# Optimization experiments

Hardware: AMD Instinct MI355X
Metric: run time of the kernel (lower is better)

Reference implementation:

```python
import jax, jax.numpy as jnp
from jax import lax

D_MODEL = 1024
BATCH = 32
SEQ = 256
DEPTH = 2
DEC_BATCH = 2
DEC_SEQ = 2048
PAST_LEN = 512

GRID_W = 64
EPS = 1e-6
N_BRANCH = 3
D_RNN = 1024
LRU_HEADS = 8
LRU_BLOCK = D_RNN // LRU_HEADS
LRU_CONV_W = 4
LRU_C = 8.0
N_HEADS = 8
N_KV_HEADS = 2
KV_GROUPS = N_HEADS // N_KV_HEADS
HEAD_DIM = 128
D_ATTN = N_HEADS * HEAD_DIM
D_KV = N_KV_HEADS * HEAD_DIM
WINDOW = 128
BLOCK_Q = 128
ROPE_BASE = 10000.0
NEG_INF = -1e30
D_POOL = 1024
POOL_WINDOWS = (2, 4, 8, 16)
POOL_GROUP = D_POOL // len(POOL_WINDOWS)
D_IN = D_RNN + D_ATTN + 2 * D_KV + D_POOL + N_BRANCH * D_MODEL
D_FF = 2816
FFN_CONV_W = 3


def rmsnorm(x, g):
    xf = x.astype(jnp.float32)
    xf = xf * lax.rsqrt(jnp.mean(xf * xf, axis=-1, keepdims=True) + EPS)
    return xf.astype(x.dtype) * g


def dwconv(x, w, b, pad_left):
    T = x.shape[1]
    width = w.shape[0]
    xp = jnp.pad(x, ((0, 0), (pad_left, width - 1 - pad_left), (0, 0)))
    y = xp[:, 0:T] * w[0]
    for k in range(1, width):
        y = y + xp[:, k:k + T] * w[k]
    return y + b


def linear_scan(a, b, h0):
    b = b.at[:, 0].add(a[:, 0] * h0)

    def combine(left, right):
        a_l, b_l = left
        a_r, b_r = right
        return a_l * a_r, a_r * b_l + b_r

    _, h = lax.associative_scan(combine, (a, b), axis=1)
    return h


def rglru_direction(x, wa, ba, wx, bx, lam, h0):
    B, T, _ = x.shape
    xb = x.reshape(B, T, LRU_HEADS, LRU_BLOCK)
    r = jax.nn.sigmoid(jnp.einsum('bthi,hij->bthj', xb, wa).reshape(B, T, D_RNN) + ba)
    i = jax.nn.sigmoid(jnp.einsum('bthi,hij->bthj', xb, wx).reshape(B, T, D_RNN) + bx)
    log_a = -LRU_C * r * jax.nn.softplus(-lam)
    a = jnp.exp(log_a)
    b = jnp.sqrt(-jnp.expm1(2.0 * log_a)) * (i * x)
    return linear_scan(a, b, h0)


def rglru_bidir(x, p, h0):
    xf = x.astype(jnp.float32)
    h0 = h0.astype(jnp.float32)
    hf = rglru_direction(xf, p['lru_wa'][0], p['lru_ba'][0], p['lru_wx'][0], p['lru_bx'][0],
                         p['lru_lambda'][0], h0[:, 0])
    hb = jnp.flip(rglru_direction(jnp.flip(xf, 1), p['lru_wa'][1], p['lru_ba'][1], p['lru_wx'][1],
                                  p['lru_bx'][1], p['lru_lambda'][1], h0[:, 1]), 1)
    final = jnp.stack([hf[:, -1], hb[:, 0]], axis=1)
    return (hf + hb).astype(x.dtype), final.astype(x.dtype)


def rope_half(x, pos):
    nf = x.shape[-1] // 2
    freqs = ROPE_BASE ** (-jnp.arange(nf, dtype=jnp.float32) / nf)
    ang = pos.astype(jnp.float32)[:, None] * freqs[None, :]
    cos = jnp.cos(ang)[None, :, None, :]
    sin = jnp.sin(ang)[None, :, None, :]
    xf = x.astype(jnp.float32)
    x1, x2 = xf[..., :nf], xf[..., nf:]
    return jnp.concatenate([x1 * cos - x2 * sin, x1 * sin + x2 * cos], axis=-1)


def axial_rope(x):
    T = x.shape[1]
    rows = T // GRID_W
    row, col = jnp.meshgrid(jnp.arange(rows), jnp.arange(GRID_W), indexing='ij')
    half = x.shape[-1] // 2
    out = jnp.concatenate([rope_half(x[..., :half], row.reshape(-1)),
                           rope_half(x[..., half:], col.reshape(-1))], axis=-1)
    return out.astype(x.dtype)


def sink_logits(sink, B):
    return jnp.broadcast_to(sink.astype(jnp.float32).reshape(1, N_KV_HEADS, KV_GROUPS, 1, 1),
                            (B, N_KV_HEADS, KV_GROUPS, BLOCK_Q, 1))


def attn_context(q, k, v, sink):
    B, S = q.shape[:2]
    scale = HEAD_DIM ** -0.5
    sink_b = sink_logits(sink, B)

    def block(j):
        qj = lax.dynamic_slice_in_dim(q, j * BLOCK_Q, BLOCK_Q, axis=1)
        qj = qj.reshape(B, BLOCK_Q, N_KV_HEADS, KV_GROUPS, HEAD_DIM)
        s = jnp.einsum('bqkgd,bckd->bkgqc', qj, k).astype(jnp.float32) * scale
        pr = jax.nn.softmax(jnp.concatenate([s, sink_b], axis=-1), axis=-1)[..., :S]
        o = jnp.einsum('bkgqc,bckd->bqkgd', pr.astype(v.dtype), v)
        return o.reshape(B, BLOCK_Q, D_ATTN)

    out = lax.map(block, jnp.arange(S // BLOCK_Q))
    return jnp.transpose(out, (1, 0, 2, 3)).reshape(B, S, D_ATTN)


def attn_latent(q, k, v, kc, vc, sink):
    B, T = q.shape[:2]
    Lc = kc.shape[1]
    span = BLOCK_Q + 2 * WINDOW
    scale = HEAD_DIM ** -0.5
    kp = jnp.pad(k, ((0, 0), (WINDOW, WINDOW), (0, 0), (0, 0)))
    vp = jnp.pad(v, ((0, 0), (WINDOW, WINDOW), (0, 0), (0, 0)))
    sink_b = sink_logits(sink, B)

    def block(j):
        start = j * BLOCK_Q
        qj = lax.dynamic_slice_in_dim(q, start, BLOCK_Q, axis=1)
        qj = qj.reshape(B, BLOCK_Q, N_KV_HEADS, KV_GROUPS, HEAD_DIM)
        kj = lax.dynamic_slice_in_dim(kp, start, span, axis=1)
        vj = lax.dynamic_slice_in_dim(vp, start, span, axis=1)
        qpos = start + jnp.arange(BLOCK_Q)
        kpos = start - WINDOW + jnp.arange(span)
        valid = ((jnp.abs(qpos[:, None] - kpos[None, :]) <= WINDOW)
                 & (kpos >= 0)[None, :] & (kpos < T)[None, :])
        s_w = jnp.einsum('bqkgd,bwkd->bkgqw', qj, kj).astype(jnp.float32) * scale
        s_w = jnp.where(valid, s_w, NEG_INF)
        s_c = jnp.einsum('bqkgd,bckd->bkgqc', qj, kc).astype(jnp.float32) * scale
        pr = jax.nn.softmax(jnp.concatenate([s_w, s_c, sink_b], axis=-1), axis=-1)
        o = (jnp.einsum('bkgqw,bwkd->bqkgd', pr[..., :span].astype(vj.dtype), vj)
             + jnp.einsum('bkgqc,bckd->bqkgd', pr[..., span:span + Lc].astype(vc.dtype), vc))
        return o.reshape(B, BLOCK_Q, D_ATTN)

    out = lax.map(block, jnp.arange(T // BLOCK_Q))
    return jnp.transpose(out, (1, 0, 2, 3)).reshape(B, T, D_ATTN)


def multiscale_pool(x, w, scale):
    B, T, _ = x.shape
    xf = x.astype(jnp.float32)
    csum = jnp.concatenate([jnp.zeros((B, 1, D_POOL), jnp.float32), jnp.cumsum(xf, axis=1)], axis=1)
    t = jnp.arange(T)
    parts = []
    for gi, win in enumerate(POOL_WINDOWS):
        c0, c1 = gi * POOL_GROUP, (gi + 1) * POOL_GROUP
        lo = jnp.clip(t - win // 2, 0, T)
        hi = jnp.clip(t + win // 2, 0, T)
        cnt = (hi - lo).astype(jnp.float32)[None, :, None]
        mean = (csum[:, hi, c0:c1] - csum[:, lo, c0:c1]) / cnt
        parts.append(mean - xf[..., c0:c1])
    pooled = jnp.stack(parts, axis=2).astype(x.dtype)
    y = jnp.einsum('btgi,gij->btgj', pooled, w).reshape(B, T, D_POOL)
    return y * scale


def trunk_layer(x, mod, p, ctx_k, ctx_v, ctx_h):
    latent = ctx_k is not None
    B, T, _ = x.shape
    shift1, scale1, gate1, shift2, scale2, gate2 = jnp.split(mod, 6, axis=-1)
    h = rmsnorm(x, p['norm1']) * (1.0 + scale1) + shift1
    proj = h @ p['w_in']
    s0 = D_RNN
    s1 = s0 + D_ATTN
    s2 = s1 + D_KV
    s3 = s2 + D_KV
    s4 = s3 + D_POOL
    xa, q, k, v, xc, g = (proj[..., :s0], proj[..., s0:s1], proj[..., s1:s2],
                          proj[..., s2:s3], proj[..., s3:s4], proj[..., s4:])
    xa = dwconv(xa, p['lru_conv'], p['lru_conv_b'], LRU_CONV_W // 2)
    h0 = ctx_h if latent else jnp.zeros((B, 2, D_RNN), x.dtype)
    ya, h_final = rglru_bidir(xa, p, h0)
    q = q.reshape(B, T, N_HEADS, HEAD_DIM)
    k = k.reshape(B, T, N_KV_HEADS, HEAD_DIM)
    v = v.reshape(B, T, N_KV_HEADS, HEAD_DIM)
    if latent:
        yb = attn_latent(axial_rope(q), axial_rope(k), v, ctx_k, ctx_v, p['attn_sink'])
    else:
        yb = attn_context(q, k, v, p['attn_sink'])
    yc = multiscale_pool(xc, p['pool_w'], p['pool_scale'])
    gates = jax.nn.sigmoid(g + p['b_gate']).reshape(B, T, N_BRANCH, D_MODEL)
    merged = (gates[:, :, 0] * (ya @ p['w_branch'][0])
              + gates[:, :, 1] * (yb @ p['w_branch'][1])
              + gates[:, :, 2] * (yc @ p['w_branch'][2]))
    x = x + gate1 * (merged @ p['w_out'])
    h2 = rmsnorm(x, p['norm2']) * (1.0 + scale2) + shift2
    up = h2 @ p['ffn_up']
    gff = dwconv(up[..., :D_FF], p['ffn_conv'], p['ffn_conv_b'], FFN_CONV_W // 2)
    x = x + gate2 * ((jax.nn.gelu(gff) * up[..., D_FF:]) @ p['ffn_down'])
    return x, k, v, h_final


def setup_inputs(seed: int = 0) -> dict:
    key = jax.random.key(seed)
    ks = iter(jax.random.split(key, 32))

    def nrm(shape, s):
        return jax.random.normal(next(ks), shape, jnp.float32) * s

    u = jax.random.uniform(next(ks), (DEPTH, 2, D_RNN), jnp.float32, minval=0.9, maxval=0.999)
    a0 = u ** (1.0 / LRU_C)
    lru_lambda = jnp.log(a0) - jnp.log1p(-a0)
    return {
        'x_prompt': nrm((BATCH, SEQ, D_MODEL), 1.0),
        'x_sample': nrm((DEC_BATCH, DEC_SEQ, D_MODEL), 1.0),
        'cache_k': nrm((DEC_BATCH, DEPTH, PAST_LEN, N_KV_HEADS, HEAD_DIM), 1.0),
        'cache_v': nrm((DEC_BATCH, DEPTH, PAST_LEN, N_KV_HEADS, HEAD_DIM), 1.0),
        'state_lru': nrm((DEC_BATCH, DEPTH, 2, D_RNN), 0.5),
        'c': nrm((DEC_BATCH, D_MODEL), 1.0),
        'c_ctx': nrm((D_MODEL,), 1.0),
        'w_ada': nrm((DEPTH, D_MODEL, 6 * D_MODEL), 0.5 * D_MODEL ** -0.5),
        'b_ada': nrm((DEPTH, 6 * D_MODEL), 0.02),
        'norm1': 1.0 + nrm((DEPTH, D_MODEL), 0.05),
        'norm2': 1.0 + nrm((DEPTH, D_MODEL), 0.05),
        'w_in': nrm((DEPTH, D_MODEL, D_IN), D_MODEL ** -0.5),
        'b_gate': nrm((DEPTH, N_BRANCH * D_MODEL), 0.1),
        'lru_conv': nrm((DEPTH, LRU_CONV_W, D_RNN), LRU_CONV_W ** -0.5),
        'lru_conv_b': nrm((DEPTH, D_RNN), 0.02),
        'lru_wa': nrm((DEPTH, 2, LRU_HEADS, LRU_BLOCK, LRU_BLOCK), LRU_BLOCK ** -0.5),
        'lru_ba': nrm((DEPTH, 2, D_RNN), 0.1),
        'lru_wx': nrm((DEPTH, 2, LRU_HEADS, LRU_BLOCK, LRU_BLOCK), LRU_BLOCK ** -0.5),
        'lru_bx': nrm((DEPTH, 2, D_RNN), 0.1),
        'lru_lambda': lru_lambda,
        'attn_sink': nrm((DEPTH, N_HEADS), 0.5),
        'pool_w': nrm((DEPTH, len(POOL_WINDOWS), POOL_GROUP, POOL_GROUP), POOL_GROUP ** -0.5),
        'pool_scale': 1.0 + nrm((DEPTH, D_POOL), 0.05),
        'w_branch': nrm((DEPTH, N_BRANCH, D_MODEL, D_MODEL), D_MODEL ** -0.5),
        'w_out': nrm((DEPTH, D_MODEL, D_MODEL), D_MODEL ** -0.5),
        'ffn_up': nrm((DEPTH, D_MODEL, 2 * D_FF), D_MODEL ** -0.5),
        'ffn_conv': nrm((DEPTH, FFN_CONV_W, D_FF), FFN_CONV_W ** -0.5),
        'ffn_conv_b': nrm((DEPTH, D_FF), 0.02),
        'ffn_down': nrm((DEPTH, D_FF, D_MODEL), D_FF ** -0.5),
        'final_norm': 1.0 + nrm((D_MODEL,), 0.05),
    }


def reference(x_prompt, x_sample, cache_k, cache_v, state_lru, c, c_ctx, w_ada, b_ada, norm1, norm2,
              w_in, b_gate, lru_conv, lru_conv_b, lru_wa, lru_ba, lru_wx, lru_bx, lru_lambda, attn_sink,
# ... rest of the reference not shown
```

## Files before the change

kernel.hip:

```cpp
#include <hip/hip_runtime.h>
#include <hip/hip_cooperative_groups.h>
#include <cstdio>
namespace cg = cooperative_groups;

#define LAS __attribute__((address_space(3)))
typedef unsigned short bf16_t;
typedef short bf16x8 __attribute__((ext_vector_type(8)));
typedef float f32x4 __attribute__((ext_vector_type(4)));
typedef unsigned u32x4 __attribute__((ext_vector_type(4)));
typedef unsigned u32x2 __attribute__((ext_vector_type(2)));
typedef short bf16x4 __attribute__((ext_vector_type(4)));

constexpr int MROWS = 12288, MCTX = 8192;
constexpr size_t S24 = (size_t)MROWS * 1024 * 2;
constexpr size_t OFF_WIN = 0;
constexpr size_t OFF_WBR = OFF_WIN + (size_t)6656 * 1024 * 2;
constexpr size_t OFF_WOUT = OFF_WBR + (size_t)3 * 1024 * 1024 * 2;
constexpr size_t OFF_WUP = OFF_WOUT + (size_t)1024 * 1024 * 2;
constexpr size_t OFF_WDN = OFF_WUP + (size_t)5632 * 1024 * 2;
constexpr size_t OFF_GW = OFF_WDN + (size_t)1024 * 2816 * 2;
constexpr size_t OFF_PW = OFF_GW + (size_t)2 * 8 * 256 * 128 * 2;
constexpr size_t OFF_MOD = OFF_PW + (size_t)4 * 256 * 256 * 2;
constexpr size_t OFF_CK = OFF_MOD + (size_t)2 * 3 * 6144 * 4;
constexpr size_t OFF_CV = OFF_CK + (size_t)2 * 2 * 512 * 256 * 2;
// ... 226 lines not shown
    __device__ __forceinline__ void operator()(const f32x4 (&acc)[2][2][4][2], const Unit& u, int wr, int wc, int fr, int fq) const {
        const int c0 = u.pn * 256 + wc * 32 + 4 * fq;
#pragma unroll
        for (int ai = 0; ai < 2; ++ai) { if (ai == 1 && u.m192 && wr == 1) continue;
#pragma unroll
            for (int m = 0; m < 4; ++m) {
                const unsigned ro = (unsigned)(u.row0 + wr * 64 + fr + ai * 128 + m * 16) * 1024u + (unsigned)c0;
                uint2 gp[4]; f32x4 tv[4];
#pragma unroll
                for (int g = 0; g < 4; ++g) { const unsigned o = ro + (g >> 1) * 128 + (g & 1) * 16;
                    gp[g] = *(const uint2*)(gt + o); tv[g] = (f32x4){0.f, 0.f, 0.f, 0.f}; if (j != 0) tv[g] = *(const f32x4*)(tmp + o); }
#pragma unroll
                for (int g = 0; g < 4; ++g) { const unsigned o = ro + (g >> 1) * 128 + (g & 1) * 16;
                    const f32x4 v = acc[ai][g >> 1][m][g & 1];
                    f32x4 r = tv[g];
                    r[0] += v[0] * bf2f((unsigned short)(gp[g].x & 0xffff)); r[1] += v[1] * bf2f((unsigned short)(gp[g].x >> 16));
                    r[2] += v[2] * bf2f((unsigned short)(gp[g].y & 0xffff)); r[3] += v[3] * bf2f((unsigned short)(gp[g].y >> 16));
                    if (j != 2) *(f32x4*)(tmp + o) = r;
                    else { uint2 pk; pk.x = pack2(r[0], r[1]); pk.y = pack2(r[2], r[3]); *(uint2*)(mg + o) = pk; } }
            } }
    }
};
struct EpiMerge {
    bf16_t* gt; const float* bgate; float* tmp; bf16_t* mg;
    __device__ __forceinline__ void operator()(const f32x4 (&acc)[2][2][4][2], const Unit& u, int wr, int wc, int fr, int fq) const {
        const int j = u.z >> 1;
        if ((u.z & 1) == 0) { EpiGate E{gt, bgate + j * 1024}; E(acc, u, wr, wc, fr, fq); }
        else if (j == 0) { EpiBranch<0> E{gt, tmp, mg}; E(acc, u, wr, wc, fr, fq); }
        else if (j == 1) { EpiBranch<1> E{gt, tmp, mg}; E(acc, u, wr, wc, fr, fq); }
        else { EpiBranch<2> E{gt, tmp, mg}; E(acc, u, wr, wc, fr, fq); }
    }
};
struct EpiRes {
    float* x; const float* mod; int goff;
    __device__ __forceinline__ void operator()(const f32x4 (&acc)[2][2][4][2], const Unit& u, int wr, int wc, int fr, int fq) const {
        const int c0 = u.pn * 256 + wc * 32 + 4 * fq;
        const int sg0 = seq_group(u.row0), sg1 = seq_group(u.row0 + (u.m192 ? 191 : 255));
        if (sg0 == sg1) {
            const float* gsrc = mod + sg0 * 6144 + goff;
            f32x4 gg[4];
#pragma unroll
            for (int g = 0; g < 4; ++g) gg[g] = *(const f32x4*)(gsrc + c0 + (g >> 1) * 128 + (g & 1) * 16);
#pragma unroll
            for (int ai = 0; ai < 2; ++ai) { if (ai == 1 && u.m192 && wr == 1) continue;
#pragma unroll
                for (int mp = 0; mp < 2; ++mp) {
                    const unsigned ro = (unsigned)(u.row0 + wr * 64 + fr + ai * 128 + mp * 32) * 1024u + (unsigned)c0;
                    f32x4 xv[8];
#pragma unroll
                    for (int k = 0; k < 8; ++k) { const int g = k & 3; xv[k] = *(const f32x4*)(x + (ro + (k >> 2) * 16384 + (g >> 1) * 128 + (g & 1) * 16)); }
#pragma unroll
                    for (int k = 0; k < 8; ++k) { const int g = k & 3, m = mp * 2 + (k >> 2); *(f32x4*)(x + (ro + (k >> 2) * 16384 + (g >> 1) * 128 + (g & 1) * 16)) = xv[k] + gg[g] * acc[ai][g >> 1][m][g & 1]; }
                } }
        } else {
#pragma unroll
            for (int ai = 0; ai < 2; ++ai) { if (ai == 1 && u.m192 && wr == 1) continue;
#pragma unroll
                for (int m = 0; m < 4; ++m) {
                    const int row = u.row0 + wr * 64 + fr + ai * 128 + m * 16;
                    const float* gsrc = mod + seq_group(row) * 6144 + goff + c0;
                    const unsigned ro = (unsigned)row * 1024u + (unsigned)c0;
                    f32x4 xv[4], gv[4];
#pragma unroll
                    for (int g = 0; g < 4; ++g) { xv[g] = *(const f32x4*)(x + (ro + (g >> 1) * 128 + (g & 1) * 16)); gv[g] = *(const f32x4*)(gsrc + (g >> 1) * 128 + (g & 1) * 16); }
#pragma unroll
                    for (int g = 0; g < 4; ++g) *(f32x4*)(x + (ro + (g >> 1) * 128 + (g & 1) * 16)) = xv[g] + gv[g] * acc[ai][g >> 1][m][g & 1];
                } }
        }
    }
};
struct EpiBf {
    bf16_t* dst; int ld;
    __device__ __forceinline__ void operator()(const f32x4 (&acc)[2][2][4][2], const Unit& u, int wr, int wc, int fr, int fq) const {
        EPI_LOOP_BEGIN
            const int col = u.pn * 256 + cl;
            uint2 pk; pk.x = pack2(v[0], v[1]); pk.y = pack2(v[2], v[3]);
            *(uint2*)(dst + (size_t)row * ld + col) = pk;
        EPI_LOOP_END
    }
};
struct EpiPool {
    bf16_t* dst; const float* scale;
    __device__ __forceinline__ void operator()(const f32x4 (&acc)[2][2][4][2], const Unit& u, int wr, int wc, int fr, int fq) const {
        const int c0 = u.pn * 256 + wc * 32 + 4 * fq;
        f32x4 sc[4];
#pragma unroll
        for (int g = 0; g < 4; ++g) sc[g] = *(const f32x4*)(scale + c0 + (g >> 1) * 128 + (g & 1) * 16);
#pragma unroll
        for (int ai = 0; ai < 2; ++ai)
#pragma unroll
            for (int m = 0; m < 4; ++m) { const int row = u.pm * 256 + wr * 64 + fr + ai * 128 + m * 16;
#pragma unroll
                for (int g = 0; g < 4; ++g) { const f32x4 v = acc[ai][g >> 1][m][g & 1] * sc[g];
                    uint2 pk; pk.x = pack2(v[0], v[1]); pk.y = pack2(v[2], v[3]);
                    *(uint2*)(dst + (size_t)row * 1024 + c0 + (g >> 1) * 128 + (g & 1) * 16) = pk; } }
    }
};
// ... 15 lines not shown
}
__device__ __noinline__ void convert_weights_(const float* p0, const float* p1, const float* p2, const float* p3, const float* p4, const float* p5, const float* p6, const float* p7, unsigned char* pws,
                                              int l, LAS unsigned char* lds, int t_begin, int t_end, int first, int stride) {
    const WPtrs P{p0, p1, p2, p3, p4, p5, p6, p7, pws};
    LAS bf16_t* sm = (LAS bf16_t*)lds;
    const int tid = otid();
    const int kk0 = tid >> 4, n4 = (tid & 15) * 4, nn = tid >> 3, ck = tid & 7;
    int t = t_begin + first;
    if (t >= t_end) return;
    TileDesc d = weight_tile(P, l, t);
    f32x4 v0 = *(const f32x4*)(d.src + (size_t)(d.k0 + kk0) * d.lds_ + d.n0 + n4), v1 = *(const f32x4*)(d.src + (size_t)(d.k0 + kk0 + 32) * d.lds_ + d.n0 + n4);
    for (;;) {
        __syncthreads();
#pragma unroll
        for (int e = 0; e < 4; ++e) { sm[(n4 + e) * 72 + kk0] = f2bf(v0[e]); sm[(n4 + e) * 72 + kk0 + 32] = f2bf(v1[e]); }
        __syncthreads();
        const TileDesc cur = d; const int tn = t + stride; const bool more = tn < t_end;
        if (more) { d = weight_tile(P, l, tn); v0 = *(const f32x4*)(d.src + (size_t)(d.k0 + kk0) * d.lds_ + d.n0 + n4); v1 = *(const f32x4*)(d.src + (size_t)(d.k0 + kk0 + 32) * d.lds_ + d.n0 + n4); }
        const u32x4 o = *(const LAS u32x4*)(sm + nn * 72 + ck * 8);
        const int nrow = cur.perm ? swap45(cur.n0 + nn) : (cur.n0 + nn);
        *(u32x4*)(cur.dst + (size_t)nrow * cur.ldd + cur.k0 + ck * 8) = o;
        if (!more) break;
        t = tn;
    }
    __syncthreads();
}

__device__ __forceinline__ void convert_weights(const Params& P, int l, LAS unsigned char* lds, int t_begin, int t_end, int first, int stride) {
    convert_weights_(P.w_in, P.w_branch, P.lru_wa, P.lru_wx, P.pool_w, P.w_out, P.ffn_up, P.ffn_down, P.ws, l, lds, t_begin, t_end, first, stride);
}

__device__ void phase0(const Params& P, LAS unsigned char* lds) {
    const int tid = otid(), G = gridDim.x, c = blockIdx.x;
    { const size_t n4 = (size_t)MROWS * 1024 / 4, nc4 = (size_t)MCTX * 1024 / 4;
      for (size_t i = (size_t)c * 512 + tid; i < n4; i += (size_t)G * 512) {
          const float4 v = i < nc4 ? ((const float4*)P.x_prompt)[i] : ((const float4*)P.x_sample)[i - nc4];
          ((float4*)P.out)[i] = v; } }
    { bf16_t* ck = (bf16_t*)(P.ws + OFF_CK); bf16_t* cv = (bf16_t*)(P.ws + OFF_CV);
      for (int i = c * 512 + tid; i < 2 * 2 * 512 * 256; i += G * 512) {
          const int e = i & 255, t = (i >> 8) & 511, b = (i >> 17) & 1, l = i >> 18;
          const size_t si = ((size_t)((b * 2 + l) * 512 + t)) * 256 + e;
          ck[i] = f2bf(P.cache_k[si]); cv[i] = f2bf(P.cache_v[si]); } }
    { float* rc = (float*)(P.ws + OFF_ROPE); float* rs = rc + 2048;
      for (int i = c * 512 + tid; i < 2048; i += G * 512) {
          const int pos = i >> 5, k = i & 31; const float fr = powf(10000.0f, -(float)k / 32.0f); const float ang = (float)pos * fr;
          rc[i] = cosf(ang); rs[i] = sinf(ang); } }
    { LAS float* sv = (LAS float*)lds;
      LAS float* red = sv + 3072;
      __syncthreads();
      for (int i = tid; i < 3072; i += 512) { const int s = i >> 10, k = i & 1023; const float x = s == 0 ? P.c_ctx[k] : P.c[(s - 1) * 1024 + k]; sv[i] = x / (1.0f + expf(-x)); }
      __syncthreads();
      float* mod = (float*)(P.ws + OFF_MOD);
      for (int it = c; it < 384; it += G) {
          const int l = it / 192, cg_ = it % 192, cl = tid & 31, kg = tid >> 5, col = cg_ * 32 + cl;
          const float* w = P.w_ada + (size_t)l * 1024 * 6144 + col;
          float a0 = 0.f, a1 = 0.f, a2 = 0.f;
#pragma unroll 16
          for (int k = kg * 64; k < kg * 64 + 64; ++k) { const float wv = w[(size_t)k * 6144]; a0 += sv[k] * wv; a1 += sv[1024 + k] * wv; a2 += sv[2048 + k] * wv; }
          red[(kg * 3 + 0) * 32 + cl] = a0; red[(kg * 3 + 1) * 32 + cl] = a1; red[(kg * 3 + 2) * 32 + cl] = a2;
          __syncthreads();
          if (tid < 96) { const int s = tid >> 5, cc = tid & 31; float sum = 0.f;
#pragma unroll
              for (int g = 0; g < 16; ++g) sum += red[(g * 3 + s) * 32 + cc];
              mod[(size_t)(l * 3 + s) * 6144 + cg_ * 32 + cc] = sum + P.b_ada[l * 6144 + cg_ * 32 + cc]; }
          __syncthreads();
      } }
}

__device__ void norm_phase(const float* __restrict__ X, const float* __restrict__ gw, const float* __restrict__ mod, int shift_off, int scale_off, bf16_t* __restrict__ H) {
    const int tid = otid(); const int lane = tid & 63, wv = blockIdx.x * 8 + (tid >> 6), nw = gridDim.x * 8;
    for (int row = wv; row < MROWS; row += nw) {
        const float* md = mod + seq_group(row) * 6144;
        f32x4 v[4]; float ss = 0.f;
#pragma unroll
        for (int i = 0; i < 4; ++i) { v[i] = *(const f32x4*)(X + (size_t)row * 1024 + i * 256 + lane * 4); ss += v[i][0] * v[i][0] + v[i][1] * v[i][1] + v[i][2] * v[i][2] + v[i][3] * v[i][3]; }
#pragma unroll
        for (int o = 32; o >= 1; o >>= 1) ss += __shfl_xor(ss, o);
        const float rstd = rsqrtf(ss * (1.0f / 1024.0f) + 1e-6f);
#pragma unroll
        for (int i = 0; i < 4; ++i) { const int col = i * 256 + lane * 4;
            const f32x4 g = *(const f32x4*)(gw + col), sc = *(const f32x4*)(md + scale_off + col), sh = *(const f32x4*)(md + shift_off + col);
            f32x4 h;
#pragma unroll
            for (int e = 0; e < 4; ++e) h[e] = v[i][e] * rstd * g[e] * (1.0f + sc[e]) + sh[e];
            uint2 pk; pk.x = pack2(h[0], h[1]); pk.y = pack2(h[2], h[3]);
            *(uint2*)(H + (size_t)row * 1024 + col) = pk; }
    }
}
__device__ void final_norm_phase(float* X, const float* __restrict__ gw) {
    const int tid = otid(); const int lane = tid & 63, wv = blockIdx.x * 8 + (tid >> 6), nw = gridDim.x * 8;
    for (int row = wv; row < MROWS; row += nw) {
        f32x4 v[4]; float ss = 0.f;
#pragma unroll
        for (int i = 0; i < 4; ++i) { v[i] = *(const f32x4*)(X + (size_t)row * 1024 + i * 256 + lane * 4); ss += v[i][0] * v[i][0] + v[i][1] * v[i][1] + v[i][2] * v[i][2] + v[i][3] * v[i][3]; }
#pragma unroll
        for (int o = 32; o >= 1; o >>= 1) ss += __shfl_xor(ss, o);
        const float rstd = rsqrtf(ss * (1.0f / 1024.0f) + 1e-6f);
#pragma unroll
        for (int i = 0; i < 4; ++i) { const int col = i * 256 + lane * 4; const f32x4 g = *(const f32x4*)(gw + col);
            f32x4 h;
#pragma unroll
            for (int e = 0; e < 4; ++e) h[e] = v[i][e] * rstd * g[e];
            *(f32x4*)(X + (size_t)row * 1024 + col) = h; }
    }
}

__device__ void pool_phase(const bf16_t* __restrict__ XC, bf16_t* __restrict__ PL) {
    const int tid = otid();
    for (int idx = blockIdx.x * 512 + tid; idx < (MROWS / 16) * 128; idx += gridDim.x * 512) {
        const int rs = (idx >> 7) * 16, ch = (idx & 127) * 8, g = ch >> 8, half = 1 << g;
        const int T = rs < MCTX ? 256 : 2048, row0 = rs < MCTX ? (rs & ~255) : MCTX + ((rs - MCTX) & ~2047), tl0 = rs - row0;
        const bf16_t* base = XC + (size_t)row0 * 1024 + ch;
        float s[8];
#pragma unroll
        for (int e = 0; e < 8; ++e) s[e] = 0.f;
        { const int lo = max(tl0 - half, 0), hi = min(tl0 + half, T);
          for (int t = lo; t < hi; ++t) { const bf16x8 x = *(const bf16x8*)(base + (size_t)t * 1024);
#pragma unroll
              for (int e = 0; e < 8; ++e) s[e] += bf2f((unsigned short)x[e]); } }
#pragma unroll 4
        for (int i = 0; i < 16; ++i) {
            const int t = tl0 + i;
            const int lo = max(t - half, 0), hi = min(t + half, T);
            const bf16x8 xs = *(const bf16x8*)(base + (size_t)t * 1024);
            const float inv = 1.0f / (float)(hi - lo);
            u32x4 o; o.x = pack2(s[0] * inv - bf2f((unsigned short)xs[0]), s[1] * inv - bf2f((unsigned short)xs[1])); o.y = pack2(s[2] * inv - bf2f((unsigned short)xs[2]), s[3] * inv - bf2f((unsigned short)xs[3]));
            o.z = pack2(s[4] * inv - bf2f((unsigned short)xs[4]), s[5] * inv - bf2f((unsigned short)xs[5])); o.w = pack2(s[6] * inv - bf2f((unsigned short)xs[6]), s[7] * inv - bf2f((unsigned short)xs[7]));
            *(u32x4*)(PL + (size_t)(row0 + t) * 1024 + ch) = o;
            if (t + half < T) { const bf16x8 x = *(const bf16x8*)(base + (size_t)(t + half) * 1024);
#pragma unroll
                for (int e = 0; e < 8; ++e) s[e] += bf2f((unsigned short)x[e]); }
            if (t - half >= 0) { const bf16x8 x = *(const bf16x8*)(base + (size_t)(t - half) * 1024);
#pragma unroll
                for (int e = 0; e < 8; ++e) s[e] -= bf2f((unsigned short)x[e]); }
        }
    }
}
__device__ __forceinline__ float gelu_tanh(float x) { const float y = 0.7978845608028654f * (x + 0.044715f * x * x * x); const float t = 1.0f - 2.0f * __builtin_amdgcn_rcpf(1.0f + __expf(2.0f * y)); return 0.5f * x * (1.0f + t); }
// ... 17 lines not shown
#pragma unroll
            for (int e = 0; e < 8; ++e) { const float gff = w0[e] * bf2f((unsigned short)um[e]) + w1[e] * bf2f((unsigned short)u0[e]) + w2[e] * bf2f((unsigned short)un[e]) + bb[e];
                r[e] = gelu_tanh(gff) * bf2f((unsigned short)vv[e]); }
            u32x4 o; o.x = pack2(r[0], r[1]); o.y = pack2(r[2], r[3]); o.z = pack2(r[4], r[5]); o.w = pack2(r[6], r[7]);
            *(u32x4*)(ACT + (size_t)(rs + i) * 2816 + ch) = o;
            um = u0; u0 = un;
        }
    }
}

__device__ __forceinline__ void rope8(bf16x8& x1, bf16x8& x2, const float* __restrict__ cs, const float* __restrict__ sn) {
#pragma unroll
    for (int e = 0; e < 8; ++e) { const float a = bf2f((unsigned short)x1[e]), b = bf2f((unsigned short)x2[e]); const float c = cs[e], s = sn[e];
        x1[e] = (short)f2bf(a * c - b * s); x2[e] = (short)f2bf(a * s + b * c); }
}
constexpr int VT_OFF = 64 * 272;
constexpr int ABUF = 64 * 272 + 64 * 288;
__device__ void attn_unit(const Params& P, int l, int u, LAS unsigned char* lds) {
    int tid_ = threadIdx.x; asm volatile("" : "+v"(tid_));
    const int tid = tid_, w = tid >> 6, lane = tid & 63, fr = lane & 15, fq = lane >> 4;
    const bf16_t* Q = (const bf16_t*)(P.ws + OFF_XAQ) + (size_t)MROWS * 1024;
    const bf16_t* KB = (const bf16_t*)(P.ws + OFF_KB); const bf16_t* VB = (const bf16_t*)(P.ws + OFF_VB);
    const bf16_t* CK = (const bf16_t*)(P.ws + OFF_CK); const bf16_t* CV = (const bf16_t*)(P.ws + OFF_CV);
    bf16_t* YB = (bf16_t*)(P.ws + OFF_YB);
    bool lat; int head, row0, T, qstart, bidx;
    if (u < 256) { lat = true; bidx = u >> 7; const int rem = u & 127; head = rem >> 4; qstart = (rem & 15) * 128; T = 2048; row0 = MCTX + bidx * 2048; }
    else { const int v = u - 256; lat = false; bidx = 0; const int seq = v >> 4, rem = v & 15; head = rem >> 1; qstart = (rem & 1) * 128; T = 256; row0 = seq * 256; }
    const int kvh = head >> 2;
    const int qpos = qstart + w * 16 + fr;
    bf16x8 qf[4];
    { const bf16_t* qp = Q + (size_t)(row0 + qpos) * 1024 + head * 128 + fq * 8;
#pragma unroll
      for (int kk = 0; kk < 4; ++kk) qf[kk] = *(const bf16x8*)(qp + kk * 32); }
    float m_run = P.attn_sink[l * 8 + head]; float l_run = (fq == 0) ? 1.0f : 0.0f;
    f32x4 o[8];
#pragma unroll
    for (int dt = 0; dt < 8; ++dt) o[dt] = (f32x4){0.f, 0.f, 0.f, 0.f};
    int wlo = 0, nwt = 4;
    if (lat) { wlo = max(0, qstart - 128); const int whi = min(T, qstart + 256); nwt = (whi - wlo) >> 6; }
    const int ntiles = nwt + (lat ? 8 : 0);
    const float scale = 0.08838834764831845f;
    const int lkey = tid >> 3, lp = tid & 7;
    bf16x8 rk[2][2], rv[2][2];
    auto tile_load = [&](int ti, bf16x8 (&k_)[2], bf16x8 (&v_)[2]) {
        const bf16_t* ksrc; const bf16_t* vsrc;
        if (ti < nwt) { const int k0 = wlo + ti * 64; ksrc = KB + (size_t)(row0 + k0) * 256 + kvh * 128; vsrc = VB + (size_t)(row0 + k0) * 256 + kvh * 128; }
        else { const int k0 = (ti - nwt) * 64; const size_t o_ = ((size_t)((l * 2 + bidx) * 512 + k0)) * 256 + kvh * 128; ksrc = CK + o_; vsrc = CV + o_; }
        const bf16_t* kr = ksrc + (size_t)lkey * 256; k_[0] = *(const bf16x8*)(kr + lp * 8); k_[1] = *(const bf16x8*)(kr + (lp + 8) * 8);
        const bf16_t* vr = vsrc + (size_t)lkey * 256; v_[0] = *(const bf16x8*)(vr + lp * 8); v_[1] = *(const bf16x8*)(vr + (lp + 8) * 8); };
    const int krow = (lkey & 32) | ((lkey & 4) << 2) | ((lkey & 24) >> 1) | (lkey & 3);
    auto tile_store = [&](int b, const bf16x8 (&k_)[2], const bf16x8 (&v_)[2]) {
        LAS unsigned char* kb_ = lds + b * ABUF; LAS unsigned char* vb_ = kb_ + VT_OFF;
        *(LAS bf16x8*)(kb_ + krow * 272 + lp * 16) = k_[0]; *(LAS bf16x8*)(kb_ + krow * 272 + (lp + 8) * 16) = k_[1];
        *(LAS bf16x8*)(vb_ + lkey * 288 + lp * 16) = v_[0]; *(LAS bf16x8*)(vb_ + lkey * 288 + (lp + 8) * 16) = v_[1]; };
    tile_load(0, rk[0], rv[0]);
    tile_load(1, rk[1], rv[1]);
    __syncthreads();
    tile_store(0, rk[0], rv[0]);
    tile_load(2, rk[0], rv[0]);
#pragma unroll 2
    for (int ti = 0; ti < ntiles; ++ti) {
        const bool win = ti < nwt; const int k0 = win ? wlo + ti * 64 : (ti - nwt) * 64;
        __syncthreads();
        if ((ti & 1) == 0) { if (ti + 1 < ntiles) tile_store(1, rk[1], rv[1]); if (ti + 3 < ntiles) tile_load(ti + 3, rk[1], rv[1]); }
        else { if (ti + 1 < ntiles) tile_store(0, rk[0], rv[0]); if (ti + 3 < ntiles) tile_load(ti + 3, rk[0], rv[0]); }
        LAS unsigned char* kb_ = lds + (ti & 1) * ABUF; LAS unsigned char* vb_ = kb_ + VT_OFF;
        f32x4 s[4];
#pragma unroll
        for (int nt = 0; nt < 4; ++nt) { s[nt] = (f32x4){0.f, 0.f, 0.f, 0.f};
#pragma unroll
            for (int kk = 0; kk < 4; ++kk) { const bf16x8 a = *(const LAS bf16x8*)(kb_ + (nt * 16 + fr) * 272 + kk * 64 + fq * 16); s[nt] = __builtin_amdgcn_mfma_f32_16x16x32_bf16(a, qf[kk], s[nt], 0, 0, 0); } }
        float mt = -3.0e38f;
#pragma unroll
        for (int nt = 0; nt < 4; ++nt)
#pragma unroll
            for (int j = 0; j < 4; ++j) { float v = s[nt][j] * scale;
                if (lat && win) { const int kp = k0 + 32 * (nt >> 1) + 8 * fq + 4 * (nt & 1) + j; const int dd = qpos - kp; if (dd > 128 || dd < -128) v = -1.0e30f; }
                s[nt][j] = v; mt = fmaxf(mt, v); }
        mt = fmaxf(mt, __shfl_xor(mt, 16)); mt = fmaxf(mt, __shfl_xor(mt, 32));
        const float mn = fmaxf(m_run, mt); const float alpha = __expf(m_run - mn); m_run = mn;
        float ps = 0.f;
#pragma unroll
        for (int nt = 0; nt < 4; ++nt)
#pragma unroll
            for (int j = 0; j < 4; ++j) { const float p = __expf(s[nt][j] - mn); ps += p; s[nt][j] = p; }
        l_run = l_run * alpha + ps;
#pragma unroll
        for (int dt = 0; dt < 8; ++dt) o[dt] = o[dt] * alpha;
#pragma unroll
        for (int s2 = 0; s2 < 2; ++s2) {
            u32x4 pu; pu[0] = pack2(s[2 * s2][0], s[2 * s2][1]); pu[1] = pack2(s[2 * s2][2], s[2 * s2][3]); pu[2] = pack2(s[2 * s2 + 1][0], s[2 * s2 + 1][1]); pu[3] = pack2(s[2 * s2 + 1][2], s[2 * s2 + 1][3]);
            const bf16x8 pf = __builtin_bit_cast(bf16x8, pu);
#pragma unroll
            for (int dt = 0; dt < 8; ++dt) {
                const bf16x4 lo = __builtin_amdgcn_ds_read_tr16_b64_v4i16((LAS bf16x4*)(vb_ + (s2 * 32 + fq * 8 + (fr >> 2)) * 288 + (dt * 16 + (fr & 3) * 4) * 2));
                const bf16x4 hi = __builtin_amdgcn_ds_read_tr16_b64_v4i16((LAS bf16x4*)(vb_ + (s2 * 32 + fq * 8 + 4 + (fr >> 2)) * 288 + (dt * 16 + (fr & 3) * 4) * 2));
                const bf16x8 af = __builtin_shufflevector(lo, hi, 0, 1, 2, 3, 4, 5, 6, 7);
                o[dt] = __builtin_amdgcn_mfma_f32_16x16x32_bf16(af, pf, o[dt], 0, 0, 0);
            }
        }
    }
    float lt = l_run; lt += __shfl_xor(lt, 16); lt += __shfl_xor(lt, 32);
    const float inv = 1.0f / lt;
    bf16_t* yp = YB + (size_t)(row0 + qpos) * 1024 + head * 128 + fq * 4;
#pragma unroll
    for (int dt = 0; dt < 8; ++dt) { uint2 pk; pk.x = pack2(o[dt][0] * inv, o[dt][1] * inv); pk.y = pack2(o[dt][2] * inv, o[dt][3] * inv); *(uint2*)(yp + dt * 16) = pk; }
}

constexpr int YT_OFF = 256 * 272;
template <int MODE, int D, int NSC>
__device__ __forceinline__ void lru_dir(const Params& P, int l, int s, int cchunk, int h, LAS unsigned char* lds, int w, int fr, int fq) {
    const bool lat = s >= 32; const int row0 = lat ? MCTX + (s - 32) * 2048 : s * 256; const int t0 = cchunk * (NSC * 64);
    constexpr int NCH = 2048 / (NSC * 64);
    const bf16_t* GW = (const bf16_t*)(P.ws + OFF_GW);
    bf16_t* YA = (bf16_t*)(P.ws + OFF_YA);
    float* SUMM = (float*)(P.ws + OFF_SUMM);
    const int chl = 16 * w + fr, ch = h * 128 + chl;
    bf16x8 bwa[4], bwx[4];
// ... 162 lines not shown
            asm volatile("s_waitcnt vmcnt(0)" ::: "memory");
        } else {
            XB_SPIN(xb_ld(&bar[XB_XGEN(b.x)]) == gen, bar);
            __builtin_amdgcn_fence(__ATOMIC_ACQUIRE, "agent");
            asm volatile("s_waitcnt vmcnt(0)" ::: "memory");
        }
    }
    __syncthreads();
}

#ifndef REPMASK
#define REPMASK 0
#endif
#define REPLOOP(i) _Pragma("unroll 1") for (int rep_ = 0; rep_ < 1 + ((REPMASK >> (i)) & 1); ++rep_)
__global__ __launch_bounds__(512, 2) void mega(Params P) {
    extern __shared__ __attribute__((aligned(16))) unsigned char shm[];
    LAS unsigned char* lds = (LAS unsigned char*)shm;
    cg::grid_group grid = cg::this_grid();
    if (threadIdx.x == 0) *(LAS u32x4*)(lds + 147456) = (u32x4){0u, 0u, 0u, 0u};
    __syncthreads();
    const XcdBarrier xb = xcd_barrier_post((unsigned*)(P.ws + OFF_BAR), (volatile LAS unsigned*)(lds + 147456));
    const int G = gridDim.x, c = blockIdx.x;
    unsigned char* ws = P.ws;
    float* X = P.out;
    bf16_t* H = (bf16_t*)(ws + OFF_H);
    const float* MOD = (const float*)(ws + OFF_MOD);

    REPLOOP(12) phase0(P, lds);
    grid.sync();
    for (int l = 0; l < 2; ++l) {
        const float* mod = MOD + (size_t)l * 3 * 6144;
        const bool hide = (G == 256);
        { const int te = hide ? (l == 0 ? 1856 : 0) : 4992; if (te > 0) convert_weights(P, l, lds, 0, te, c, G); }
        REPLOOP(1) norm_phase(X, P.norm1 + l * 1024, mod, 0, 1024, H);
        REPLOOP(11) xcd_barrier_(xb.bar, xb.x, xb.st);
        REPLOOP(2) { Sched S{(const char*)H, (const char*)(ws + OFF_WIN), 1024, 1024, 0, 48, 14, G, c, 256};
          EpiIn E{(bf16_t*)(ws + OFF_XAQ), (bf16_t*)(ws + OFF_XC), (bf16_t*)(ws + OFF_KB), (bf16_t*)(ws + OFF_VB), P.out + OUT_K, P.out + OUT_V, (const float*)(ws + OFF_ROPE), l};
          gemm_phase(lds, S, 1024, E); }
        if (hide && l == 0 && c >= 160) convert_weights(P, l, lds, 1856, 2624, c - 160, G - 160);
        REPLOOP(11) xcd_barrier_(xb.bar, xb.x, xb.st);
        REPLOOP(3) pool_phase((const bf16_t*)(ws + OFF_XC), (bf16_t*)(ws + OFF_PL));
        for (int it = c; it < 1280; it += G) {
            if (it < 256) { REPLOOP(4) attn_unit(P, l, it, lds); }
            else if (it < 512) { const int v = it - 256; REPLOOP(5) lru_unit<0, 4>(P, l, v >> 3, 0, v & 7, lds); }
            else if (it < 768) { const int q = it - 512; REPLOOP(5) lru_unit<1, 2>(P, l, 32 + (q >> 7), (q >> 3) & 15, q & 7, lds); }
            else { REPLOOP(7) attn_unit(P, l, it - 768 + 256, lds); }
        }
        REPLOOP(11) xcd_barrier_(xb.bar, xb.x, xb.st);
        { Sched S{(const char*)(ws + OFF_PL), (const char*)(ws + OFF_PW), 1024, 256, 256, 48, 4, G, c, 256};
          EpiPool E{(bf16_t*)(ws + OFF_XC), P.pool_scale + l * 1024};
          gemm_phase(lds, S, 256, E); }
#ifndef NO_LRU
        for (int it = G - 1 - c; it < 256; it += G) lru_unit<0, 2>(P, l, 32 + (it >> 7), (it >> 3) & 15, it & 7, lds);
#endif
        REPLOOP(11) xcd_barrier_(xb.bar, xb.x, xb.st);
        REPLOOP(6) { MergeSched S{(const char*)ws, 1024, 1024, c};
          EpiMerge E{(bf16_t*)(ws + OFF_GT), P.b_gate + l * 3072, (float*)(ws + OFF_XAQ), (bf16_t*)(ws + OFF_PL)};
          gemm_phase(lds, S, 1024, E); }
        if (hide && c >= 192) convert_weights(P, l, lds, 2624, 4992, c - 192, G - 192);
        REPLOOP(11) xcd_barrier_(xb.bar, xb.x, xb.st);
        { Sched S{(const char*)(ws + OFF_PL), (const char*)(ws + OFF_WOUT), 1024, 1024, 0, 64, 4, G, c, 192};
          EpiRes E{X, mod, 2048};
          gemm_phase<EpiRes, Sched, true>(lds, S, 1024, E); }
        REPLOOP(11) xcd_barrier_(xb.bar, xb.x, xb.st);
        norm_phase(X, P.norm2 + l * 1024, mod, 3072, 4096, H);
        REPLOOP(11) xcd_barrier_(xb.bar, xb.x, xb.st);
        REPLOOP(9) { Sched S{(const char*)H, (const char*)(ws + OFF_WUP), 1024, 1024, 0, 48, 22, G, c, 256};
          EpiBf E{(bf16_t*)(ws + OFF_U), 5632};
          gemm_phase(lds, S, 1024, E); }
        if (hide && l == 0 && c >= 32) convert_weights(P, l + 1, lds, 0, 2624, c - 32, G - 32);
        REPLOOP(11) xcd_barrier_(xb.bar, xb.x, xb.st);
        REPLOOP(10) act_phase((const bf16_t*)(ws + OFF_U), (bf16_t*)(ws + OFF_ACT), P.ffn_conv + (size_t)l * 3 * 2816, P.ffn_conv_b + l * 2816);
        REPLOOP(11) xcd_barrier_(xb.bar, xb.x, xb.st);
        { Sched S{(const char*)(ws + OFF_ACT), (const char*)(ws + OFF_WDN), 2816, 2816, 0, 64, 4, G, c, 192};
          EpiRes E{X, mod, 5120};
          gemm_phase<EpiRes, Sched, true>(lds, S, 2816, E); }
        REPLOOP(11) xcd_barrier_(xb.bar, xb.x, xb.st);
    }
    final_norm_phase(X, P.final_norm);
}

extern "C" void kernel_launch(void* const* d_in, const int* in_sizes, int n_in, void* d_out, int out_size, void* d_ws, size_t ws_size, hipStream_t stream) {
    constexpr size_t kDynLds = 147456 + 16;
    static int grid_blocks = 0;
    if (!grid_blocks) {
        int dev = 0, cus = 0, per_cu = 0;
        hipGetDevice(&dev);
        hipDeviceGetAttribute(&cus, hipDeviceAttributeMultiprocessorCount, dev);
        hipFuncSetAttribute((const void*)mega, hipFuncAttributeMaxDynamicSharedMemorySize, (int)kDynLds);
        hipOccupancyMaxActiveBlocksPerMultiprocessor(&per_cu, mega, 512, kDynLds);
        if (per_cu < 1) per_cu = 1;
        if (per_cu > 1) per_cu = 1;
        grid_blocks = cus * per_cu;
    }
    Params p{};
    const float** pp = (const float**)&p;
    for (int i = 0; i < 30; ++i) pp[i] = (const float*)d_in[i];
    p.out = (float*)d_out; p.ws = (unsigned char*)d_ws;
    if (ws_size < OFF_END) { fprintf(stderr, "workspace too small: %zu < %zu\n", ws_size, (size_t)OFF_END); }
    hipMemsetAsync((unsigned char*)d_ws + OFF_BAR, 0, 16384, stream);
    void* args[] = {&p};
    hipError_t e = hipLaunchCooperativeKernel((void*)mega, dim3(grid_blocks), dim3(512), args, kDynLds, stream);
    if (e != hipSuccess) fprintf(stderr, "cooperative launch failed: %s (grid %d)\n", hipGetErrorString(e), grid_blocks);
}
```

Baseline: 1.910 ms.

## Read inputs directly in layer-0 norm and residual, drop copy; exp2 softmax; multi-row norm

Removes the phase-0 copy of x_prompt/x_sample into the output residual buffer. Layer 0's first norm and the first residual epilogue now read the original inputs directly and write the residual to X. The norm phase is restructured to load three rows per wave before reducing, for more memory-level parallelism. Attention softmax folds log2(e) into the scale and sink and uses hardware exp2. The cost is extra address selection in the epilogue loads.

```diff
diff --git a/kernel.hip b/kernel.hip
--- a/kernel.hip
+++ b/kernel.hip
@@ -282,7 +282,8 @@
     }
 };
 struct EpiRes {
-    float* x; const float* mod; int goff;
+    float* x; const float* mod; int goff; const float* xa; const float* xb;
+    __device__ __forceinline__ const float* src(unsigned o) const { return o < (unsigned)MCTX * 1024u ? xa + o : xb + (o - (unsigned)MCTX * 1024u); }
     __device__ __forceinline__ void operator()(const f32x4 (&acc)[2][2][4][2], const Unit& u, int wr, int wc, int fr, int fq) const {
         const int c0 = u.pn * 256 + wc * 32 + 4 * fq;
         const int sg0 = seq_group(u.row0), sg1 = seq_group(u.row0 + (u.m192 ? 191 : 255));
@@ -298,7 +299,7 @@
                     const unsigned ro = (unsigned)(u.row0 + wr * 64 + fr + ai * 128 + mp * 32) * 1024u + (unsigned)c0;
                     f32x4 xv[8];
 #pragma unroll
-                    for (int k = 0; k < 8; ++k) { const int g = k & 3; xv[k] = *(const f32x4*)(x + (ro + (k >> 2) * 16384 + (g >> 1) * 128 + (g & 1) * 16)); }
+                    for (int k = 0; k < 8; ++k) { const int g = k & 3; xv[k] = *(const f32x4*)src(ro + (k >> 2) * 16384 + (g >> 1) * 128 + (g & 1) * 16); }
 #pragma unroll
                     for (int k = 0; k < 8; ++k) { const int g = k & 3, m = mp * 2 + (k >> 2); *(f32x4*)(x + (ro + (k >> 2) * 16384 + (g >> 1) * 128 + (g & 1) * 16)) = xv[k] + gg[g] * acc[ai][g >> 1][m][g & 1]; }
                 } }
@@ -312,7 +313,7 @@
                     const unsigned ro = (unsigned)row * 1024u + (unsigned)c0;
                     f32x4 xv[4], gv[4];
 #pragma unroll
-                    for (int g = 0; g < 4; ++g) { xv[g] = *(const f32x4*)(x + (ro + (g >> 1) * 128 + (g & 1) * 16)); gv[g] = *(const f32x4*)(gsrc + (g >> 1) * 128 + (g & 1) * 16); }
+                    for (int g = 0; g < 4; ++g) { xv[g] = *(const f32x4*)src(ro + (g >> 1) * 128 + (g & 1) * 16); gv[g] = *(const f32x4*)(gsrc + (g >> 1) * 128 + (g & 1) * 16); }
 #pragma unroll
                     for (int g = 0; g < 4; ++g) *(f32x4*)(x + (ro + (g >> 1) * 128 + (g & 1) * 16)) = xv[g] + gv[g] * acc[ai][g >> 1][m][g & 1];
                 } }
@@ -394,10 +395,6 @@
 
 __device__ void phase0(const Params& P, LAS unsigned char* lds) {
     const int tid = otid(), G = gridDim.x, c = blockIdx.x;
-    { const size_t n4 = (size_t)MROWS * 1024 / 4, nc4 = (size_t)MCTX * 1024 / 4;
-      for (size_t i = (size_t)c * 512 + tid; i < n4; i += (size_t)G * 512) {
-          const float4 v = i < nc4 ? ((const float4*)P.x_prompt)[i] : ((const float4*)P.x_sample)[i - nc4];
-          ((float4*)P.out)[i] = v; } }
     { bf16_t* ck = (bf16_t*)(P.ws + OFF_CK); bf16_t* cv = (bf16_t*)(P.ws + OFF_CV);
       for (int i = c * 512 + tid; i < 2 * 2 * 512 * 256; i += G * 512) {
           const int e = i & 255, t = (i >> 8) & 511, b = (i >> 17) & 1, l = i >> 18;
@@ -429,43 +426,43 @@
       } }
 }
 
-__device__ void norm_phase(const float* __restrict__ X, const float* __restrict__ gw, const float* __restrict__ mod, int shift_off, int scale_off, bf16_t* __restrict__ H) {
+template <bool FINAL>
+__device__ __forceinline__ void norm_rows(float* X, const float* xa, const float* xb, const float* __restrict__ gw, const float* __restrict__ mod, int shift_off, int scale_off, bf16_t* __restrict__ H) {
     const int tid = otid(); const int lane = tid & 63, wv = blockIdx.x * 8 + (tid >> 6), nw = gridDim.x * 8;
-    for (int row = wv; row < MROWS; row += nw) {
-        const float* md = mod + seq_group(row) * 6144;
-        f32x4 v[4]; float ss = 0.f;
-#pragma unroll
-        for (int i = 0; i < 4; ++i) { v[i] = *(const f32x4*)(X + (size_t)row * 1024 + i * 256 + lane * 4); ss += v[i][0] * v[i][0] + v[i][1] * v[i][1] + v[i][2] * v[i][2] + v[i][3] * v[i][3]; }
-#pragma unroll
-        for (int o = 32; o >= 1; o >>= 1) ss += __shfl_xor(ss, o);
-        const float rstd = rsqrtf(ss * (1.0f / 1024.0f) + 1e-6f);
-#pragma unroll
-        for (int i = 0; i < 4; ++i) { const int col = i * 256 + lane * 4;
-            const f32x4 g = *(const f32x4*)(gw + col), sc = *(const f32x4*)(md + scale_off + col), sh = *(const f32x4*)(md + shift_off + col);
-            f32x4 h;
-#pragma unroll
-            for (int e = 0; e < 4; ++e) h[e] = v[i][e] * rstd * g[e] * (1.0f + sc[e]) + sh[e];
-            uint2 pk; pk.x = pack2(h[0], h[1]); pk.y = pack2(h[2], h[3]);
-            *(uint2*)(H + (size_t)row * 1024 + col) = pk; }
-    }
-}
-__device__ void final_norm_phase(float* X, const float* __restrict__ gw) {
-    const int tid = otid(); const int lane = tid & 63, wv = blockIdx.x * 8 + (tid >> 6), nw = gridDim.x * 8;
-    for (int row = wv; row < MROWS; row += nw) {
-        f32x4 v[4]; float ss = 0.f;
-#pragma unroll
-        for (int i = 0; i < 4; ++i) { v[i] = *(const f32x4*)(X + (size_t)row * 1024 + i * 256 + lane * 4); ss += v[i][0] * v[i][0] + v[i][1] * v[i][1] + v[i][2] * v[i][2] + v[i][3] * v[i][3]; }
-#pragma unroll
-        for (int o = 32; o >= 1; o >>= 1) ss += __shfl_xor(ss, o);
-        const float rstd = rsqrtf(ss * (1.0f / 1024.0f) + 1e-6f);
-#pragma unroll
-        for (int i = 0; i < 4; ++i) { const int col = i * 256 + lane * 4; const f32x4 g = *(const f32x4*)(gw + col);
-            f32x4 h;
-#pragma unroll
-            for (int e = 0; e < 4; ++e) h[e] = v[i][e] * rstd * g[e];
-            *(f32x4*)(X + (size_t)row * 1024 + col) = h; }
-    }
-}
+    constexpr int R = 3;
+    for (int row0 = wv; row0 < MROWS; row0 += R * nw) {
+        f32x4 v[R][4];
+#pragma unroll
+        for (int r = 0; r < R; ++r) { const int row = row0 + r * nw;
+#pragma unroll
+            for (int i = 0; i < 4; ++i) v[r][i] = row < MROWS ? *(const f32x4*)((row < MCTX ? xa + (size_t)row * 1024 : xb + (size_t)(row - MCTX) * 1024) + i * 256 + lane * 4) : (f32x4){0.f, 0.f, 0.f, 0.f}; }
+#pragma unroll
+        for (int r = 0; r < R; ++r) { const int row = row0 + r * nw; if (row >= MROWS) continue;
+            float ss = 0.f;
+#pragma unroll
+            for (int i = 0; i < 4; ++i) ss += v[r][i][0] * v[r][i][0] + v[r][i][1] * v[r][i][1] + v[r][i][2] * v[r][i][2] + v[r][i][3] * v[r][i][3];
+#pragma unroll
+            for (int o = 32; o >= 1; o >>= 1) ss += __shfl_xor(ss, o);
+            const float rstd = rsqrtf(ss * (1.0f / 1024.0f) + 1e-6f);
+            const float* md = mod + seq_group(row) * 6144;
+#pragma unroll
+            for (int i = 0; i < 4; ++i) { const int col = i * 256 + lane * 4;
+                const f32x4 g = *(const f32x4*)(gw + col);
+                if (FINAL) { f32x4 h;
+#pragma unroll
+                    for (int e = 0; e < 4; ++e) h[e] = v[r][i][e] * rstd * g[e];
+                    *(f32x4*)(X + (size_t)row * 1024 + col) = h; }
+                else { const f32x4 sc = *(const f32x4*)(md + scale_off + col), sh = *(const f32x4*)(md + shift_off + col);
+                    f32x4 h;
+#pragma unroll
+                    for (int e = 0; e < 4; ++e) h[e] = v[r][i][e] * rstd * g[e] * (1.0f + sc[e]) + sh[e];
+                    uint2 pk; pk.x = pack2(h[0], h[1]); pk.y = pack2(h[2], h[3]);
+                    *(uint2*)(H + (size_t)row * 1024 + col) = pk; } }
+        }
+    }
+}
+__device__ void norm_phase(const float* xa, const float* xb, const float* __restrict__ gw, const float* __restrict__ mod, int shift_off, int scale_off, bf16_t* __restrict__ H) { norm_rows<false>(nullptr, xa, xb, gw, mod, shift_off, scale_off, H); }
+__device__ void final_norm_phase(float* X, const float* __restrict__ gw) { norm_rows<true>(X, X, X + (size_t)MCTX * 1024, gw, nullptr, 0, 0, nullptr); }
 
 __device__ void pool_phase(const bf16_t* __restrict__ XC, bf16_t* __restrict__ PL) {
     const int tid = otid();
@@ -549,14 +546,14 @@
     { const bf16_t* qp = Q + (size_t)(row0 + qpos) * 1024 + head * 128 + fq * 8;
 #pragma unroll
       for (int kk = 0; kk < 4; ++kk) qf[kk] = *(const bf16x8*)(qp + kk * 32); }
-    float m_run = P.attn_sink[l * 8 + head]; float l_run = (fq == 0) ? 1.0f : 0.0f;
+    float m_run = P.attn_sink[l * 8 + head] * 1.4426950408889634f; float l_run = (fq == 0) ? 1.0f : 0.0f;
     f32x4 o[8];
 #pragma unroll
     for (int dt = 0; dt < 8; ++dt) o[dt] = (f32x4){0.f, 0.f, 0.f, 0.f};
     int wlo = 0, nwt = 4;
     if (lat) { wlo = max(0, qstart - 128); const int whi = min(T, qstart + 256); nwt = (whi - wlo) >> 6; }
     const int ntiles = nwt + (lat ? 8 : 0);
-    const float scale = 0.08838834764831845f;
+    const float scale = 0.08838834764831845f * 1.4426950408889634f;
     const int lkey = tid >> 3, lp = tid & 7;
     bf16x8 rk[2][2], rv[2][2];
     auto tile_load = [&](int ti, bf16x8 (&k_)[2], bf16x8 (&v_)[2]) {
@@ -595,12 +592,12 @@
                 if (lat && win) { const int kp = k0 + 32 * (nt >> 1) + 8 * fq + 4 * (nt & 1) + j; const int dd = qpos - kp; if (dd > 128 || dd < -128) v = -1.0e30f; }
                 s[nt][j] = v; mt = fmaxf(mt, v); }
         mt = fmaxf(mt, __shfl_xor(mt, 16)); mt = fmaxf(mt, __shfl_xor(mt, 32));
-        const float mn = fmaxf(m_run, mt); const float alpha = __expf(m_run - mn); m_run = mn;
+        const float mn = fmaxf(m_run, mt); const float alpha = __builtin_amdgcn_exp2f(m_run - mn); m_run = mn;
         float ps = 0.f;
 #pragma unroll
         for (int nt = 0; nt < 4; ++nt)
 #pragma unroll
-            for (int j = 0; j < 4; ++j) { const float p = __expf(s[nt][j] - mn); ps += p; s[nt][j] = p; }
+            for (int j = 0; j < 4; ++j) { const float p = __builtin_amdgcn_exp2f(s[nt][j] - mn); ps += p; s[nt][j] = p; }
         l_run = l_run * alpha + ps;
 #pragma unroll
         for (int dt = 0; dt < 8; ++dt) o[dt] = o[dt] * alpha;
@@ -829,7 +826,8 @@
         const float* mod = MOD + (size_t)l * 3 * 6144;
         const bool hide = (G == 256);
         { const int te = hide ? (l == 0 ? 1856 : 0) : 4992; if (te > 0) convert_weights(P, l, lds, 0, te, c, G); }
-        REPLOOP(1) norm_phase(X, P.norm1 + l * 1024, mod, 0, 1024, H);
+        const float* xa0 = l == 0 ? P.x_prompt : X; const float* xb0 = l == 0 ? P.x_sample : X + (size_t)MCTX * 1024;
+        REPLOOP(1) norm_phase(xa0, xb0, P.norm1 + l * 1024, mod, 0, 1024, H);
         REPLOOP(11) xcd_barrier_(xb.bar, xb.x, xb.st);
         REPLOOP(2) { Sched S{(const char*)H, (const char*)(ws + OFF_WIN), 1024, 1024, 0, 48, 14, G, c, 256};
           EpiIn E{(bf16_t*)(ws + OFF_XAQ), (bf16_t*)(ws + OFF_XC), (bf16_t*)(ws + OFF_KB), (bf16_t*)(ws + OFF_VB), P.out + OUT_K, P.out + OUT_V, (const float*)(ws + OFF_ROPE), l};
@@ -857,10 +855,10 @@
         if (hide && c >= 192) convert_weights(P, l, lds, 2624, 4992, c - 192, G - 192);
         REPLOOP(11) xcd_barrier_(xb.bar, xb.x, xb.st);
         { Sched S{(const char*)(ws + OFF_PL), (const char*)(ws + OFF_WOUT), 1024, 1024, 0, 64, 4, G, c, 192};
-          EpiRes E{X, mod, 2048};
+          EpiRes E{X, mod, 2048, xa0, xb0};
           gemm_phase<EpiRes, Sched, true>(lds, S, 1024, E); }
         REPLOOP(11) xcd_barrier_(xb.bar, xb.x, xb.st);
-        norm_phase(X, P.norm2 + l * 1024, mod, 3072, 4096, H);
+        norm_phase(X, X + (size_t)MCTX * 1024, P.norm2 + l * 1024, mod, 3072, 4096, H);
         REPLOOP(11) xcd_barrier_(xb.bar, xb.x, xb.st);
         REPLOOP(9) { Sched S{(const char*)H, (const char*)(ws + OFF_WUP), 1024, 1024, 0, 48, 22, G, c, 256};
           EpiBf E{(bf16_t*)(ws + OFF_U), 5632};
@@ -870,7 +868,7 @@
         REPLOOP(10) act_phase((const bf16_t*)(ws + OFF_U), (bf16_t*)(ws + OFF_ACT), P.ffn_conv + (size_t)l * 3 * 2816, P.ffn_conv_b + l * 2816);
         REPLOOP(11) xcd_barrier_(xb.bar, xb.x, xb.st);
         { Sched S{(const char*)(ws + OFF_ACT), (const char*)(ws + OFF_WDN), 2816, 2816, 0, 64, 4, G, c, 192};
-          EpiRes E{X, mod, 5120};
+          EpiRes E{X, mod, 5120, X, X + (size_t)MCTX * 1024};
           gemm_phase<EpiRes, Sched, true>(lds, S, 2816, E); }
         REPLOOP(11) xcd_barrier_(xb.bar, xb.x, xb.st);
     }
```

After: 1.876 ms. About the same (-1.8%).
